# Kernel tuning notes

Measured on AMD Instinct MI355X. Metric: run time of the kernel, lower is better.

## Reference

```python
"""Hybrid bidirectional encoder trunk (Hymba-style parallel head groups), DEPTH layers,
applied with the same weights to two request groups.

Each layer: [macaron half-step SwiGLU FFN] -> [parallel mixer: windowed GQA attention with
per-head sink logits || FNet 2-D Fourier mixing over channel groups] -> [macaron half-step SwiGLU FFN].
Every sub-layer: sandwich RMSNorm (pre and post) with adaLN shift/scale/gate from the conditioning c.

Inputs:  x_prompt (BATCH, SEQ, D_MODEL), x_sample (DEC_BATCH, DEC_SEQ, D_MODEL),
         c_prompt (BATCH, D_MODEL), c_sample (DEC_BATCH, D_MODEL), weights stacked over DEPTH.
Outputs: (y_prompt (BATCH, SEQ, D_MODEL), y_sample (DEC_BATCH, DEC_SEQ, D_MODEL)).
"""
import jax, jax.numpy as jnp
from jax import lax

D_MODEL = 2048
BATCH = 1
SEQ = 8192
DEPTH = 2
DEC_BATCH = 4
DEC_SEQ = 8192

MIX_WIDTH = D_MODEL
HEAD_DIM = 128
ATTN_WIDTH = MIX_WIDTH // 2
N_Q_HEADS = ATTN_WIDTH // HEAD_DIM
N_KV_HEADS = 2
Q_PER_KV = N_Q_HEADS // N_KV_HEADS
KV_WIDTH = N_KV_HEADS * HEAD_DIM
FOURIER_WIDTH = MIX_WIDTH - ATTN_WIDTH
N_FOURIER_GROUPS = 8
FOURIER_GROUP_DIM = FOURIER_WIDTH // N_FOURIER_GROUPS
IN_PROJ_WIDTH = ATTN_WIDTH + 2 * KV_WIDTH + FOURIER_WIDTH
WINDOW = 128
BLOCK = 128
ROPE_THETA = 10000.0
D_FF = 5632
N_SUBLAYERS = 3
N_MOD = 3
RMS_EPS = 1e-6
MOD_SCALE = 0.1
NEG_INF = -1e30


def rms_norm(x, g):
    xf = x.astype(jnp.float32)
    y = xf * lax.rsqrt(jnp.mean(xf * xf, axis=-1, keepdims=True) + RMS_EPS)
    return (y * g.astype(jnp.float32)).astype(x.dtype)


def rope_tables(seq_len):
    inv_freq = ROPE_THETA ** (-jnp.arange(0, HEAD_DIM, 2, dtype=jnp.float32) / HEAD_DIM)
    ang = jnp.arange(seq_len, dtype=jnp.float32)[:, None] * inv_freq[None, :]
    return jnp.cos(ang), jnp.sin(ang)


def apply_rope(t, cos, sin):
    tf = t.astype(jnp.float32)
    t1, t2 = tf[..., : HEAD_DIM // 2], tf[..., HEAD_DIM // 2:]
    c = cos[None, :, None, :]
    s = sin[None, :, None, :]
    return jnp.concatenate([t1 * c - t2 * s, t1 * s + t2 * c], axis=-1).astype(t.dtype)


def band_mask(seq_len):
    nb = seq_len // BLOCK
    n = jnp.arange(nb)[:, None, None]
    i = jnp.arange(BLOCK)[None, :, None]
    j = jnp.arange(3 * BLOCK)[None, None, :]
    qpos = n * BLOCK + i
    kpos = (n - 1) * BLOCK + j
    return (jnp.abs(qpos - kpos) <= WINDOW) & (kpos >= 0) & (kpos < seq_len)


def windowed_gqa_attention(q, k, v, sink, cos, sin, mask):
    B, S, _ = q.shape
    nb = S // BLOCK
    q = apply_rope(q.reshape(B, S, N_Q_HEADS, HEAD_DIM), cos, sin)
    k = apply_rope(k.reshape(B, S, N_KV_HEADS, HEAD_DIM), cos, sin)
    v = v.reshape(B, S, N_KV_HEADS, HEAD_DIM)
    qb = q.reshape(B, nb, BLOCK, N_KV_HEADS, Q_PER_KV, HEAD_DIM)

    def band(t):
        tp = jnp.pad(t, ((0, 0), (BLOCK, BLOCK), (0, 0), (0, 0)))
        tp = tp.reshape(B, nb + 2, BLOCK, N_KV_HEADS, HEAD_DIM)
        return jnp.concatenate([tp[:, :-2], tp[:, 1:-1], tp[:, 2:]], axis=2)

    kb, vb = band(k), band(v)
    scores = jnp.einsum('bnqhgd,bnkhd->bnhgqk', qb, kb,
                        preferred_element_type=jnp.float32) * (HEAD_DIM ** -0.5)
    scores = jnp.where(mask[None, :, None, None], scores, NEG_INF)
    sink_l = sink.astype(jnp.float32).reshape(1, 1, N_KV_HEADS, Q_PER_KV, 1, 1)
    m = jnp.maximum(jnp.max(scores, axis=-1, keepdims=True), sink_l)
    p = jnp.exp(scores - m)
    probs = p / (jnp.sum(p, axis=-1, keepdims=True) + jnp.exp(sink_l - m))
    out = jnp.einsum('bnhgqk,bnkhd->bnqhgd', probs.astype(v.dtype), vb)
    return out.reshape(B, S, ATTN_WIDTH)


def fourier_mix(u, w_lin):
    B, S, _ = u.shape
    ug = u.reshape(B, S, N_FOURIER_GROUPS, FOURIER_GROUP_DIM).astype(jnp.float32)
    f = jnp.fft.fft2(ug, axes=(1, 3), norm='ortho').real.astype(u.dtype)
    out = jnp.einsum('bsgc,gce->bsge', f, w_lin)
    return out.reshape(B, S, FOURIER_WIDTH)


def swiglu(h, w_gate, w_up, w_down):
    return (jax.nn.silu(h @ w_gate) * (h @ w_up)) @ w_down


def encoder_trunk(x, c, w_mod, b_mod, pre_g, post_g, ffn_w_gate, ffn_w_up, ffn_w_down,
                  w_in, attn_sink, fourier_w, branch_g, w_out):
    B, S, D = x.shape
    cos, sin = rope_tables(S)
    mask = band_mask(S)
    c_act = jax.nn.silu(c)
    for l in range(DEPTH):
        mod = (c_act @ w_mod[l] + b_mod[l]).reshape(B, N_SUBLAYERS, N_MOD, D)

        def pre(xx, j):
            shift = mod[:, j, 0][:, None, :]
            scale = mod[:, j, 1][:, None, :]
            return rms_norm(xx, pre_g[l, j]) * (1.0 + scale) + shift

        def post(xx, y, j, weight):
            gate = mod[:, j, 2][:, None, :]
            return xx + weight * (1.0 + gate) * rms_norm(y, post_g[l, j])

        h = pre(x, 0)
        x = post(x, swiglu(h, ffn_w_gate[l, 0], ffn_w_up[l, 0], ffn_w_down[l, 0]), 0, 0.5)

        h = pre(x, 1)
        proj = h @ w_in[l]
        q = proj[..., :ATTN_WIDTH]
        k = proj[..., ATTN_WIDTH:ATTN_WIDTH + KV_WIDTH]
        v = proj[..., ATTN_WIDTH + KV_WIDTH:ATTN_WIDTH + 2 * KV_WIDTH]
        u = proj[..., ATTN_WIDTH + 2 * KV_WIDTH:]
        a_out = rms_norm(windowed_gqa_attention(q, k, v, attn_sink[l], cos, sin, mask), branch_g[l, 0])
        f_out = rms_norm(fourier_mix(u, fourier_w[l]), branch_g[l, 1])
        y = jnp.concatenate([a_out, f_out], axis=-1) @ w_out[l]
        x = post(x, y, 1, 1.0)

        h = pre(x, 2)
        x = post(x, swiglu(h, ffn_w_gate[l, 1], ffn_w_up[l, 1], ffn_w_down[l, 1]), 2, 0.5)
    return x


def setup_inputs(seed: int = 0) -> dict:
    key = jax.random.key(seed)
    ks = jax.random.split(key, 18)
    f32 = jnp.float32

    def nrm(k, shape, scale):
        return jax.random.normal(k, shape, f32) * scale

    return {
        "x_prompt": nrm(ks[0], (BATCH, SEQ, D_MODEL), 1.0),
        "x_sample": nrm(ks[1], (DEC_BATCH, DEC_SEQ, D_MODEL), 1.0),
        "c_prompt": nrm(ks[2], (BATCH, D_MODEL), 1.0),
        "c_sample": nrm(ks[3], (DEC_BATCH, D_MODEL), 1.0),
        "w_mod": nrm(ks[4], (DEPTH, D_MODEL, N_SUBLAYERS * N_MOD * D_MODEL), MOD_SCALE * D_MODEL ** -0.5),
        "b_mod": nrm(ks[5], (DEPTH, N_SUBLAYERS * N_MOD * D_MODEL), 0.01),
        "pre_g": 1.0 + nrm(ks[6], (DEPTH, N_SUBLAYERS, D_MODEL), 0.05),
        "post_g": 1.0 + nrm(ks[7], (DEPTH, N_SUBLAYERS, D_MODEL), 0.05),
        "ffn_w_gate": nrm(ks[8], (DEPTH, 2, D_MODEL, D_FF), D_MODEL ** -0.5),
        "ffn_w_up": nrm(ks[9], (DEPTH, 2, D_MODEL, D_FF), D_MODEL ** -0.5),
        "ffn_w_down": nrm(ks[10], (DEPTH, 2, D_FF, D_MODEL), D_FF ** -0.5),
        "w_in": nrm(ks[11], (DEPTH, D_MODEL, IN_PROJ_WIDTH), D_MODEL ** -0.5),
        "attn_sink": nrm(ks[12], (DEPTH, N_Q_HEADS), 0.5),
        "fourier_w": nrm(ks[13], (DEPTH, N_FOURIER_GROUPS, FOURIER_GROUP_DIM, FOURIER_GROUP_DIM), FOURIER_GROUP_DIM ** -0.5),
        "branch_g": 1.0 + nrm(ks[14], (DEPTH, 2, ATTN_WIDTH), 0.05),
        "w_out": nrm(ks[15], (DEPTH, MIX_WIDTH, D_MODEL), MIX_WIDTH ** -0.5),
    }


def reference(x_prompt, x_sample, c_prompt, c_sample, w_mod, b_mod, pre_g, post_g,
              ffn_w_gate, ffn_w_up, ffn_w_down, w_in, attn_sink, fourier_w, branch_g, w_out):
    y_prompt = encoder_trunk(x_prompt, c_prompt, w_mod, b_mod, pre_g, post_g, ffn_w_gate, ffn_w_up,
                             ffn_w_down, w_in, attn_sink, fourier_w, branch_g, w_out)
    y_sample = encoder_trunk(x_sample, c_sample, w_mod, b_mod, pre_g, post_g, ffn_w_gate, ffn_w_up,
                             ffn_w_down, w_in, attn_sink, fourier_w, branch_g, w_out)
    return (y_prompt, y_sample)
```

## Files before the change

kernel.hip:

```cpp
#include <hip/hip_runtime.h>
#include <cstdio>
#include <cstdint>

#define LAS __attribute__((address_space(3)))
#define GAS __attribute__((address_space(1)))
typedef unsigned short bf16;
typedef short bf16x8 __attribute__((ext_vector_type(8)));
typedef float f32x4 __attribute__((ext_vector_type(4)));
typedef float f32x2 __attribute__((ext_vector_type(2)));
typedef unsigned u32x4 __attribute__((ext_vector_type(4)));
typedef int i32x4 __attribute__((ext_vector_type(4)));
typedef unsigned u32x2 __attribute__((ext_vector_type(2)));
typedef GAS unsigned gu32;

constexpr int DM = 2048, SEQ = 8192, NSEQ = 5, M = NSEQ * SEQ, DFF = 5632, DEPTH = 2;
constexpr int NQ = 1024, NKV = 256, NIN = 2560, NMOD = 18432;
constexpr float RMS_EPS = 1e-6f;
constexpr float QSCALE = 0.08838834764831845f * 1.4426950408889634f;
constexpr float LOG2E = 1.4426950408889634f;
constexpr int NWAVES = 8, NTHREADS = 512;

constexpr size_t MiB = 1u << 20;
constexpr size_t WS_CTL = 0, CTL_ZERO_BYTES = 1 * MiB;
constexpr size_t WS_AMAX = 262144;
constexpr size_t WS_COEF = 1 * MiB;
constexpr size_t WS_SA = WS_COEF + 768 * 1024;
constexpr size_t WS_ROPE = 2 * MiB;
constexpr size_t WS_D1 = 6 * MiB;
constexpr size_t WS_D2 = 6 * MiB + 65536;
constexpr size_t WS_WCS = 7 * MiB;
constexpr size_t WS_W = 9 * MiB;
constexpr size_t W_GU = 0;
constexpr size_t W_D = W_GU + (size_t)2 * 11264 * 2048 * 2;
constexpr size_t W_QK = W_D + (size_t)2 * 2048 * 5632 * 2;
constexpr size_t W_V = W_QK + (size_t)2304 * 2048 * 2;
constexpr size_t W_Z = W_V + (size_t)256 * 2048 * 2;
constexpr size_t W_O = W_Z + (size_t)1024 * 2048 * 2;
constexpr size_t W_LAYER = W_O + (size_t)2048 * 2048 * 2;
static_assert(W_LAYER == 154 * MiB, "weights per layer");
constexpr size_t WS_X = WS_W + 2 * W_LAYER;
constexpr size_t WS_Y = WS_X + 160 * MiB;
constexpr size_t WS_BIG = WS_Y + 160 * MiB;
constexpr size_t WS_Q = WS_BIG, WS_KB = WS_BIG + 80 * MiB, WS_VT = WS_BIG + 100 * MiB, WS_Z1 = WS_BIG + 120 * MiB, WS_Y2 = WS_BIG + 280 * MiB, WS_U = WS_Y2;
constexpr size_t WS_END = WS_BIG + 440 * MiB;
static_assert((size_t)M * DFF * 2 == 440 * MiB && (size_t)M * DM * 2 == 160 * MiB, "sizes");

constexpr int RING_BYTES = 131072;
constexpr int LDSCTL_OFF = 147456, MISC_OFF = LDSCTL_OFF + 320, SSQ_OFF = LDSCTL_OFF + 512;
constexpr int LDS_BYTES = 147456 + 2048;

#define LDS_WAIT() asm volatile("s_waitcnt lgkmcnt(0)" ::: "memory")
#define VM_WAIT() asm volatile("s_waitcnt vmcnt(0)" ::: "memory")
__device__ __forceinline__ unsigned f2bf(float f) { unsigned u = __builtin_bit_cast(unsigned, f); return (u + 0x7fffu + ((u >> 16) & 1u)) >> 16; }
__device__ __forceinline__ unsigned pk2(float lo, float hi) { return f2bf(lo) | (f2bf(hi) << 16); }
__device__ __forceinline__ float bflo(unsigned w) { return __builtin_bit_cast(float, w << 16); }
__device__ __forceinline__ float bfhi(unsigned w) { return __builtin_bit_cast(float, w & 0xffff0000u); }
__device__ __forceinline__ unsigned cvt_pk_bf16(float lo, float hi) { unsigned r; asm volatile("v_cvt_pk_bf16_f32 %0, %1, %2" : "=v"(r) : "v"(lo), "v"(hi)); return r; }

__device__ __forceinline__ int lane_fresh() { int l; asm volatile("v_mbcnt_lo_u32_b32 %0, -1, 0\n\tv_mbcnt_hi_u32_b32 %0, -1, %0" : "=v"(l)); return l; }
__device__ __forceinline__ size_t opaque_zero() { size_t z = 0; asm volatile("" : "+s"(z)); return z; }
namespace pg8 {
constexpr int BM = 256, BK = 64, HALF = 128, HTB = HALF * BK * 2, STAGE_BYTES = 8 * HTB, NXCD = 8, WGM = 4;
__host__ __device__ __forceinline__ int lds_byte(int r, int c) { const int st = (r >> 4) * 2 + (c >> 5), rr = r & 15, cc = c & 31, ob = rr * 64 + cc * 2; return st * 1024 + (ob ^ (((ob >> 9) & 1) << 5)); }
__host__ __device__ __forceinline__ void stage_rc(int b, int& R, int& C) { const int st = b / 1024, sb = b % 1024, swz = sb ^ (((sb >> 9) & 1) << 5); R = (st >> 1) * 16 + swz / 64; C = (st & 1) * 32 + (swz % 64) / 2; }
__host__ __device__ __forceinline__ int perm32(int rho) { const int n = rho >> 4, i = rho & 15; return 8 * (i >> 2) + 4 * n + (i & 3); }

struct Unit { int pm, pn; };
struct StaticOrder {
    int nM, nN, nwg, G, c;
    __device__ void init(int Mr, int Nc, int G_, int c_) { nM = Mr / BM; nN = Nc / BM; nwg = nM * nN; G = G_; c = c_; }
    __device__ bool next(int i, Unit& u) const {
        const long L = (long)i * G + c; if (L >= nwg) return false;
        int wgid = (int)L; { const int q = nwg / NXCD, r = nwg % NXCD, xcd = wgid % NXCD, off = wgid / NXCD; wgid = (xcd < r ? xcd * (q + 1) : r * (q + 1) + (xcd - r) * q) + off; }
        const int nig = WGM * nN, gid = wgid / nig, fm = gid * WGM, gsz = (nM - fm) < WGM ? (nM - fm) : WGM;
        u.pm = fm + ((wgid % nig) % gsz); u.pn = (wgid % nig) / gsz; return true;
    }
};

struct GeoPlain {
    const char* A; const char* B; int K;
    __device__ __forceinline__ int nt() const { return K / BK; }
    __device__ __forceinline__ const char* a_base(const Unit& u) const { return A + (size_t)u.pm * BM * K * 2; }
    __device__ __forceinline__ const char* b_base(const Unit& u) const { return B + (size_t)u.pn * BM * K * 2; }
    __device__ __forceinline__ unsigned a_off(int R, int C) const { return (unsigned)(R * K + C) * 2u; }
    __device__ __forceinline__ unsigned b_off(int R, int C) const { return (unsigned)(R * K + C) * 2u; }
    __device__ __forceinline__ size_t a_hstep() const { return (size_t)HALF * K * 2; }
    __device__ __forceinline__ size_t b_hstep() const { return (size_t)HALF * K * 2; }
    __device__ __forceinline__ size_t a_kstep() const { return BK * 2; }
    __device__ __forceinline__ size_t b_kstep() const { return BK * 2; }
};
struct GeoP1 {
    const char* A; const char* B;
    __device__ __forceinline__ int nt() const { return 2; }
    __device__ __forceinline__ const char* a_base(const Unit& u) const { return A + (size_t)u.pm * 256 * 128 * 2; }
    __device__ __forceinline__ const char* b_base(const Unit& u) const { return B + ((size_t)(u.pn >> 5) * SEQ + 4 * (u.pn & 31)) * 1024 * 2 + (size_t)u.pm * 128 * 2; }
    __device__ __forceinline__ unsigned a_off(int R, int C) const { return (unsigned)(R * 128 + C) * 2u; }
    __device__ __forceinline__ unsigned b_off(int R, int C) const { return (unsigned)((128 * (R & 63) + (R >> 6)) * 1024 + C) * 2u; }
    __device__ __forceinline__ size_t a_hstep() const { return (size_t)HALF * 128 * 2; }
    __device__ __forceinline__ size_t b_hstep() const { return (size_t)2 * 1024 * 2; }
    __device__ __forceinline__ size_t a_kstep() const { return BK * 2; }
    __device__ __forceinline__ size_t b_kstep() const { return BK * 2; }
};
struct GeoP2 {
    const char* A; const char* B;
    __device__ __forceinline__ int nt() const { return 2; }
    __device__ __forceinline__ const char* a_base(const Unit&) const { return A + opaque_zero(); }
    __device__ __forceinline__ const char* b_base(const Unit& u) const { const int ep = u.pn & 63, g = (u.pn >> 6) & 7, b = u.pn >> 9; return B + ((size_t)(g * 256 + 2 * ep) * M + (size_t)b * SEQ) * 2; }
    __device__ __forceinline__ unsigned a_off(int R, int C) const { return (unsigned)(R * 128 + C) * 2u; }
    __device__ __forceinline__ unsigned b_off(int R, int C) const { return (unsigned)(R * 64 + C) * 2u; }
    __device__ __forceinline__ size_t a_hstep() const { return (size_t)HALF * 128 * 2; }
    __device__ __forceinline__ size_t b_hstep() const { return (size_t)M * 2; }
    __device__ __forceinline__ size_t a_kstep() const { return BK * 2; }
    __device__ __forceinline__ size_t b_kstep() const { return (size_t)128 * M * 2; }
};

struct EpiSwiGLU8;
template <class E> struct AccT { using T = f32x4; static constexpr bool I8 = false; };
template <> struct AccT<EpiSwiGLU8> { using T = i32x4; static constexpr bool I8 = true; };
template <class Epi, class Geo>
__device__ __forceinline__ void gemm_phase(LAS unsigned char* lds, const int wid_in, const Geo geo, const StaticOrder& S, const Epi& E) {
    int wid = wid_in; asm volatile("" : "+s"(wid));
    const int lane = lane_fresh(), tid = wid * 64 + lane, wr = wid >> 2, wc = wid & 3, fr = lane & 15, fq = lane >> 4;
    const int nt = geo.nt();
    unsigned voffA[2], voffB[2];
#pragma unroll
    for (int i = 0; i < 2; ++i) { int R, C; stage_rc(tid * 16 + i * 8192, R, C); const int Rb = (R & ~31) + perm32(R & 31);
        voffA[i] = geo.a_off(R, C); voffB[i] = geo.b_off(Rb, C); }
    const size_t kstepA = geo.a_kstep(), kstepB = geo.b_kstep(), hstepA = geo.a_hstep(), hstepB = geo.b_hstep();
    const unsigned ldsw = (unsigned)wid * 1024u;
    const int aoff = lds_byte(wr * 64 + fr, fq * 8), boff = lds_byte(wc * 32 + fr, fq * 8);
#define PG8_SA(b, h) (((b) * 2 + (h)) * HTB)
#define PG8_SB(b, h) ((4 + (b) * 2 + (h)) * HTB)
#define PG8_STAGE(bufoff, gbase, voff) do { _Pragma("unroll") for (int _i = 0; _i < 2; ++_i) \
        __builtin_amdgcn_global_load_lds((const unsigned*)((const char*)(gbase) + (voff)[_i]), (LAS unsigned*)(lds + (bufoff) + ldsw + _i * 8192), 16, 0, 0); } while (0)
#define PG8_LDA(dst, b, h) do { _Pragma("unroll") for (int m = 0; m < 4; ++m) _Pragma("unroll") for (int k = 0; k < 2; ++k) dst[m][k] = *(const LAS bf16x8*)(lds + PG8_SA(b, h) + aoff + m * 2048 + k * 1024); } while (0)
#define PG8_LDB(dst, b, h) do { _Pragma("unroll") for (int n = 0; n < 2; ++n) _Pragma("unroll") for (int k = 0; k < 2; ++k) dst[n][k] = *(const LAS bf16x8*)(lds + PG8_SB(b, h) + boff + n * 2048 + k * 1024); } while (0)
#define PG8_MMA(ai, bj, At, Bt) do { if constexpr ((ai) == 1 && Epi::SKIP_AI1) break; __builtin_amdgcn_s_setprio(1); _Pragma("unroll") for (int m = 0; m < 4; ++m) _Pragma("unroll") for (int n = 0; n < 2; ++n) _Pragma("unroll") for (int k = 0; k < 2; ++k) \
        { if constexpr (AccT<Epi>::I8) acc[ai][bj][m][n] = __builtin_amdgcn_mfma_i32_16x16x64_i8(__builtin_bit_cast(i32x4, Bt[n][k]), __builtin_bit_cast(i32x4, At[m][k]), acc[ai][bj][m][n], 0, 0, 0); \
          else acc[ai][bj][m][n] = __builtin_amdgcn_mfma_f32_16x16x32_bf16(Bt[n][k], At[m][k], acc[ai][bj][m][n], 0, 0, 0); } __builtin_amdgcn_s_setprio(0); } while (0)
#define PG8_WAIT_V(n) asm volatile("s_waitcnt vmcnt(" #n ")" ::: "memory")
#define PG8_WAIT_L(n) asm volatile("s_waitcnt lgkmcnt(" #n ")" ::: "memory")
#define PG8_BAR __builtin_amdgcn_s_barrier()
#define PG8_SCHED __builtin_amdgcn_sched_barrier(0)
    Unit cur, nxt; int ui = 0;
    if (!S.next(0, cur)) return;
    typedef typename AccT<Epi>::T acc_t;
    acc_t acc[2][2][4][2];
#pragma unroll
    for (int a = 0; a < 2; ++a)
#pragma unroll
        for (int b = 0; b < 2; ++b)
#pragma unroll
            for (int m = 0; m < 4; ++m)
#pragma unroll
                for (int n = 0; n < 2; ++n) acc[a][b][m][n] = (acc_t){0, 0, 0, 0};
    bf16x8 At[4][2], B0[2][2], B1[2][2];
    const char* cA = geo.a_base(cur); const char* cB = geo.b_base(cur);
    PG8_STAGE(PG8_SB(0, 0), cB, voffB); PG8_STAGE(PG8_SB(0, 1), cB + hstepB, voffB); PG8_STAGE(PG8_SA(0, 0), cA, voffA); PG8_STAGE(PG8_SA(0, 1), cA + hstepA, voffA);
    if (wr == 1) PG8_BAR;
    PG8_WAIT_V(2); PG8_BAR;
    PG8_STAGE(PG8_SB(1, 0), cB + kstepB, voffB); PG8_STAGE(PG8_SA(1, 0), cA + kstepA, voffA); PG8_STAGE(PG8_SB(1, 1), cB + hstepB + kstepB, voffB);
    PG8_WAIT_V(6); PG8_BAR;
    for (;;) {
        const bool has_next = S.next(ui + 1, nxt);
        const char* nA = has_next ? geo.a_base(nxt) : cA; const char* nB = has_next ? geo.b_base(nxt) : cB;
        for (int t = 0; t < nt; t += 2) {
            const bool last = (t == nt - 2);
            if constexpr (AccT<Epi>::I8) { if (t == 0) E.stage(lds + RING_BYTES + (ui & 1) * 2048 + wid * 256, cur, wid, lane_fresh()); }
            const char* a1 = cA + (size_t)(t + 1) * kstepA;
            const char* a2 = last ? nA : cA + (size_t)(t + 2) * kstepA; const char* b2 = last ? nB : cB + (size_t)(t + 2) * kstepB;
            const char* a3 = a2 + kstepA; const char* b3 = b2 + kstepB;
            PG8_LDB(B0, 0, 0); PG8_LDB(B1, 0, 1); PG8_SCHED; PG8_LDA(At, 0, 0); PG8_STAGE(PG8_SA(1, 1), a1 + hstepA, voffA);
            PG8_WAIT_V(8); PG8_WAIT_L(0); PG8_BAR; PG8_MMA(0, 0, At, B0); PG8_MMA(0, 1, At, B1); PG8_BAR; PG8_SCHED;
            PG8_LDA(At, 0, 1); PG8_STAGE(PG8_SB(0, 0), b2, voffB); PG8_STAGE(PG8_SB(0, 1), b2 + hstepB, voffB); PG8_STAGE(PG8_SA(0, 0), a2, voffA);
            PG8_WAIT_V(8); PG8_WAIT_L(0); PG8_BAR; PG8_MMA(1, 0, At, B0); PG8_MMA(1, 1, At, B1); PG8_BAR; PG8_SCHED;
            PG8_LDB(B0, 1, 0); PG8_LDB(B1, 1, 1); PG8_SCHED; PG8_LDA(At, 1, 0); PG8_STAGE(PG8_SA(0, 1), a2 + hstepA, voffA);
            PG8_WAIT_V(8); PG8_WAIT_L(0); PG8_BAR; PG8_MMA(0, 0, At, B0); PG8_MMA(0, 1, At, B1); PG8_BAR; PG8_SCHED;
            PG8_LDA(At, 1, 1); PG8_STAGE(PG8_SB(1, 0), b3, voffB); PG8_STAGE(PG8_SB(1, 1), b3 + hstepB, voffB); PG8_STAGE(PG8_SA(1, 0), a3, voffA);
            PG8_WAIT_V(8); PG8_WAIT_L(0); PG8_BAR; PG8_MMA(1, 0, At, B0); PG8_MMA(1, 1, At, B1); PG8_BAR; PG8_SCHED;
        }
        if (wr == 0) PG8_BAR;
        { const int le = lane_fresh();
          if constexpr (AccT<Epi>::I8) E(acc, cur, wr, wc, le & 15, le >> 4, (const LAS float*)(lds + RING_BYTES + (ui & 1) * 2048));
          else E(acc, cur, wr, wc, le & 15, le >> 4); }
        if (!has_next) break;
#pragma unroll
        for (int a = 0; a < 2; ++a)
#pragma unroll
            for (int b = 0; b < 2; ++b)
#pragma unroll
                for (int m = 0; m < 4; ++m)
#pragma unroll
                    for (int n = 0; n < 2; ++n) acc[a][b][m][n] = (acc_t){0, 0, 0, 0};
        cur = nxt; cA = nA; cB = nB; ++ui;
        if (wr == 1) PG8_BAR;
    }
    PG8_WAIT_V(0);
    PG8_BAR;
#undef PG8_SA
#undef PG8_SB
#undef PG8_STAGE
#undef PG8_LDA
#undef PG8_LDB
#undef PG8_MMA
#undef PG8_WAIT_V
#undef PG8_WAIT_L
#undef PG8_BAR
#undef PG8_SCHED
}

struct EpiBf16 {
    static constexpr bool SKIP_AI1 = false;
    bf16* O; size_t ldc;
    __device__ __forceinline__ void operator()(const f32x4 (&acc)[2][2][4][2], const Unit& u, int wr, int wc, int fr, int fq) const {
        const int row0 = u.pm * BM + wr * 64 + fr, col0 = u.pn * BM + wc * 32 + 8 * fq;
#pragma unroll
        for (int ai = 0; ai < 2; ++ai)
#pragma unroll
            for (int m = 0; m < 4; ++m) { bf16* rowp = O + (size_t)(row0 + ai * HALF + m * 16) * ldc + col0;
#pragma unroll
                for (int bj = 0; bj < 2; ++bj) { const f32x4 v0 = acc[ai][bj][m][0], v1 = acc[ai][bj][m][1];
                    u32x4 w; w.x = cvt_pk_bf16(v0[0], v0[1]); w.y = cvt_pk_bf16(v0[2], v0[3]); w.z = cvt_pk_bf16(v1[0], v1[1]); w.w = cvt_pk_bf16(v1[2], v1[3]);
                    *(u32x4*)(rowp + bj * HALF) = w; } }
    }
};
__device__ __forceinline__ float silu_mul(float g, float u) { return g * u * __builtin_amdgcn_rcpf(1.0f + __expf(-g)); }
struct EpiSwiGLU {
    static constexpr bool SKIP_AI1 = false;
    bf16* O;
    __device__ __forceinline__ void operator()(const f32x4 (&acc)[2][2][4][2], const Unit& u, int wr, int wc, int fr, int fq) const {
        const int row0 = u.pm * BM + wr * 64 + fr, col0 = u.pn * HALF + wc * 32 + 8 * fq;
#pragma unroll
        for (int ai = 0; ai < 2; ++ai)
#pragma unroll
            for (int m = 0; m < 4; ++m) { bf16* rowp = O + (size_t)(row0 + ai * HALF + m * 16) * DFF + col0;
                const f32x4 g0 = acc[ai][0][m][0], g1 = acc[ai][0][m][1], u0 = acc[ai][1][m][0], u1 = acc[ai][1][m][1];
                u32x4 w; w.x = cvt_pk_bf16(silu_mul(g0[0], u0[0]), silu_mul(g0[1], u0[1])); w.y = cvt_pk_bf16(silu_mul(g0[2], u0[2]), silu_mul(g0[3], u0[3]));
                w.z = cvt_pk_bf16(silu_mul(g1[0], u1[0]), silu_mul(g1[1], u1[1])); w.w = cvt_pk_bf16(silu_mul(g1[2], u1[2]), silu_mul(g1[3], u1[3]));
                *(u32x4*)rowp = w; }
    }
};
struct EpiSwiGLU8 {
    static constexpr bool SKIP_AI1 = false;
    bf16* O; const float* SA; const unsigned* AM;
    __device__ __forceinline__ void stage(LAS unsigned char* dst, const Unit& u, int wid, int lane) const {
        const unsigned* g = (wid < 4) ? (const unsigned*)SA + u.pm * BM + wid * 64 + lane : AM + u.pn * BM + (wid - 4) * 64 + lane;
        __builtin_amdgcn_global_load_lds(g, (LAS unsigned*)dst, 4, 0, 0);
    }
    __device__ __forceinline__ void operator()(const i32x4 (&acc)[2][2][4][2], const Unit& u, int wr, int wc, int fr, int fq, const LAS float* sl) const {
        const int row0 = u.pm * BM + wr * 64 + fr, col0 = u.pn * HALF + wc * 32 + 8 * fq;
        f32x4 sg[2], su[2]; float sa[2][4];
#pragma unroll
        for (int n = 0; n < 2; ++n) { sg[n] = *(const LAS f32x4*)(sl + 256 + wc * 32 + 8 * fq + 4 * n); su[n] = *(const LAS f32x4*)(sl + 256 + HALF + wc * 32 + 8 * fq + 4 * n); }
#pragma unroll
        for (int ai = 0; ai < 2; ++ai)
#pragma unroll
            for (int m = 0; m < 4; ++m) sa[ai][m] = sl[wr * 64 + fr + ai * HALF + m * 16];
#pragma unroll
        for (int n = 0; n < 2; ++n) { sg[n] *= (1.0f / 127.0f); su[n] *= (1.0f / 127.0f); }
#pragma unroll
        for (int ai = 0; ai < 2; ++ai)
#pragma unroll
            for (int m = 0; m < 4; ++m) { bf16* rowp = O + (size_t)(row0 + ai * HALF + m * 16) * DFF + col0; const float s = sa[ai][m];
                const f32x4 g0 = __builtin_convertvector(acc[ai][0][m][0], f32x4) * (sg[0] * s), g1 = __builtin_convertvector(acc[ai][0][m][1], f32x4) * (sg[1] * s);
                const f32x4 u0 = __builtin_convertvector(acc[ai][1][m][0], f32x4) * (su[0] * s), u1 = __builtin_convertvector(acc[ai][1][m][1], f32x4) * (su[1] * s);
                u32x4 w; w.x = cvt_pk_bf16(silu_mul(g0[0], u0[0]), silu_mul(g0[1], u0[1])); w.y = cvt_pk_bf16(silu_mul(g0[2], u0[2]), silu_mul(g0[3], u0[3]));
                w.z = cvt_pk_bf16(silu_mul(g1[0], u1[0]), silu_mul(g1[1], u1[1])); w.w = cvt_pk_bf16(silu_mul(g1[2], u1[2]), silu_mul(g1[3], u1[3]));
                *(u32x4*)rowp = w; }
    }
};
struct EpiRope {
    static constexpr bool SKIP_AI1 = false;
    static constexpr bool HOOK = false;
    bf16* Q; bf16* KB; const float* COS; const float* SIN; bf16* U;
    __device__ __forceinline__ void operator()(const f32x4 (&acc)[2][2][4][2], const Unit& u, int wr, int wc, int fr, int fq) const {
        if (u.pn >= 5) {
            const int row0u = u.pm * BM + wr * 64 + fr, col0 = (u.pn - 5) * BM + wc * 32 + 8 * fq;
#pragma unroll
            for (int ai = 0; ai < 2; ++ai)
#pragma unroll
                for (int m = 0; m < 4; ++m) { bf16* rowp = U + (size_t)(row0u + ai * HALF + m * 16) * 1024 + col0;
#pragma unroll
                    for (int bj = 0; bj < 2; ++bj) { const f32x4 v0 = acc[ai][bj][m][0], v1 = acc[ai][bj][m][1];
                        u32x4 w; w.x = cvt_pk_bf16(v0[0], v0[1]); w.y = cvt_pk_bf16(v0[2], v0[3]); w.z = cvt_pk_bf16(v1[0], v1[1]); w.w = cvt_pk_bf16(v1[2], v1[3]);
                        *(u32x4*)(rowp + bj * HALF) = w; } }
            return;
        }
        const int row0 = u.pm * BM + wr * 64 + fr, hsel = wc >> 1, d0 = 32 * (wc & 1) + 8 * fq;
        const bool isq = u.pn < 4; const float sc = isq ? QSCALE : 1.0f;
        bf16* base = isq ? Q + (2 * u.pn + hsel) * 128 + d0 : KB + hsel * 128 + d0; const size_t ld = isq ? NQ : NKV;
#pragma unroll
        for (int ai = 0; ai < 2; ++ai) {
            f32x4 c0[4], c1[4], s0[4], s1[4];
#pragma unroll
            for (int m = 0; m < 4; ++m) { const int pos = (row0 + ai * HALF + m * 16) & (SEQ - 1);
                c0[m] = *(const f32x4*)(COS + pos * 64 + d0); c1[m] = *(const f32x4*)(COS + pos * 64 + d0 + 4); s0[m] = *(const f32x4*)(SIN + pos * 64 + d0); s1[m] = *(const f32x4*)(SIN + pos * 64 + d0 + 4); }
            u32x4 w1[4], w2[4];
#pragma unroll
            for (int m = 0; m < 4; ++m) {
                const f32x4 a0 = acc[ai][0][m][0], a1 = acc[ai][0][m][1], b0 = acc[ai][1][m][0], b1 = acc[ai][1][m][1];
                const f32x4 o10 = (a0 * c0[m] - b0 * s0[m]) * sc, o11 = (a1 * c1[m] - b1 * s1[m]) * sc, o20 = (a0 * s0[m] + b0 * c0[m]) * sc, o21 = (a1 * s1[m] + b1 * c1[m]) * sc;
                w1[m].x = cvt_pk_bf16(o10[0], o10[1]); w1[m].y = cvt_pk_bf16(o10[2], o10[3]); w1[m].z = cvt_pk_bf16(o11[0], o11[1]); w1[m].w = cvt_pk_bf16(o11[2], o11[3]);
                w2[m].x = cvt_pk_bf16(o20[0], o20[1]); w2[m].y = cvt_pk_bf16(o20[2], o20[3]); w2[m].z = cvt_pk_bf16(o21[0], o21[1]); w2[m].w = cvt_pk_bf16(o21[2], o21[3]); }
#pragma unroll
            for (int m = 0; m < 4; ++m) { bf16* rp = base + (size_t)(row0 + ai * HALF + m * 16) * ld; *(u32x4*)rp = w1[m]; *(u32x4*)(rp + 64) = w2[m]; }
        }
    }
};
struct EpiTwiddle {
    static constexpr bool SKIP_AI1 = false;
    bf16* Y2;
    __device__ __forceinline__ void operator()(const f32x4 (&acc)[2][2][4][2], const Unit& u, int wr, int wc, int fr, int fq) const {
        if (wr != 0) return;
        int zz = 0; asm volatile("" : "+v"(zz));
        const int ep = u.pn & 63, g = (u.pn >> 6) & 7, b = u.pn >> 9, s20 = wc * 32 + 8 * fq + zz;
#pragma unroll
        for (int m = 0; m < 4; ++m) { const int k1 = 16 * m + fr;
#pragma unroll
            for (int bj = 0; bj < 2; ++bj) { const int e = 2 * ep + bj; bf16* rp = Y2 + ((size_t)((b * 64 + k1) * 8 + g) * 128 + e) * 256 + s20;
                float re[8], im[8];
#pragma unroll
                for (int n = 0; n < 2; ++n)
#pragma unroll
                    for (int i = 0; i < 4; ++i) { const int s2 = s20 + 4 * n + i; const float fr_ = (float)((k1 * s2) & 8191) * (1.0f / 8192.0f);
                        const float ct = __builtin_amdgcn_cosf(fr_), st = __builtin_amdgcn_sinf(fr_); const float yr = acc[0][bj][m][n][i], yi = acc[1][bj][m][n][i];
                        re[4 * n + i] = yr * ct + yi * st; im[4 * n + i] = yi * ct - yr * st; }
                u32x4 w1, w2; w1.x = cvt_pk_bf16(re[0], re[1]); w1.y = cvt_pk_bf16(re[2], re[3]); w1.z = cvt_pk_bf16(re[4], re[5]); w1.w = cvt_pk_bf16(re[6], re[7]);
                w2.x = cvt_pk_bf16(im[0], im[1]); w2.y = cvt_pk_bf16(im[2], im[3]); w2.z = cvt_pk_bf16(im[4], im[5]); w2.w = cvt_pk_bf16(im[6], im[7]);
                *(u32x4*)rp = w1; *(u32x4*)(rp + 128) = w2; } }
    }
};
struct EpiDftOut {
    static constexpr bool SKIP_AI1 = true;
    bf16* MIX;
    __device__ __forceinline__ void operator()(const f32x4 (&acc)[2][2][4][2], const Unit& u, int wr, int wc, int fr, int fq) const {
        const int gp = u.pn & 3, k1 = (u.pn >> 2) & 63, b = u.pn >> 8;
#pragma unroll
        for (int m = 0; m < 4; ++m) { const int k2 = 64 * wr + 16 * m + fr; bf16* rp = MIX + (size_t)(b * SEQ + k1 + 64 * k2) * DM + 1024 + gp * 256 + wc * 32 + 8 * fq;
#pragma unroll
            for (int bj = 0; bj < 2; ++bj) { const f32x4 v0 = acc[0][bj][m][0], v1 = acc[0][bj][m][1];
                u32x4 w; w.x = cvt_pk_bf16(v0[0], v0[1]); w.y = cvt_pk_bf16(v0[2], v0[3]); w.z = cvt_pk_bf16(v1[0], v1[1]); w.w = cvt_pk_bf16(v1[2], v1[3]);
                *(u32x4*)(rp + bj * 128) = w; } }
    }
};
}

#define XB_TMO      128
#define XB_XCNT(j)  (256  + 64 * (j))
#define XB_XSUB(j)  (1280 + 64 * (j))
#define XB_XGEN(j)  (2304 + 64 * (j))
#define XB_TOP      3328
#define XB_TOPGEN   3392
#define XCD_BAR_WORDS 3456
#define XB_SPIN_CAP (1u << 18)
__device__ __forceinline__ unsigned xb_ld(unsigned* p)              { return __hip_atomic_load(p, __ATOMIC_RELAXED, __HIP_MEMORY_SCOPE_AGENT); }
__device__ __forceinline__ unsigned xb_add(unsigned* p, unsigned v) { return __hip_atomic_fetch_add(p, v, __ATOMIC_RELAXED, __HIP_MEMORY_SCOPE_AGENT); }
__device__ __forceinline__ unsigned xb_xcc_id() { return (unsigned)__builtin_amdgcn_s_getreg((3 << 11) | 20) & 0xFu; }
#define XB_SPIN(cond, bar) do { unsigned _sp = 0; while (cond) { __builtin_amdgcn_s_sleep(1); \
    if ((++_sp & 255u) == 0u) { if (xb_ld(&(bar)[XB_TMO])) break; if (_sp > XB_SPIN_CAP) { atomicAdd(&(bar)[XB_TMO], 1u); break; } } } } while (0)
struct XcdBarrier { unsigned* bar; unsigned x; volatile LAS unsigned* st; };
__device__ __forceinline__ XcdBarrier xcd_barrier_post(unsigned* bar, volatile LAS unsigned* st) {
    XcdBarrier b; b.bar = bar; b.x = xb_xcc_id(); b.st = st;
    if (threadIdx.x == 0) (void)xb_add(&bar[XB_XCNT(b.x)], 1u);
    return b;
}
__device__ __forceinline__ void xcd_barrier_complete(unsigned* bar, unsigned x, unsigned& nloc, unsigned& nx) {
    const unsigned G = gridDim.x * gridDim.y * gridDim.z;
    unsigned sum, cnt, mine, sp = 0u;
    for (;;) {
        sum = 0u; cnt = 0u; mine = 0u;
#pragma unroll
        for (unsigned j = 0; j < 16; ++j) { const unsigned c = xb_ld(&bar[XB_XCNT(j)]); sum += c; cnt += (c > 0u) ? 1u : 0u; mine = (j == x) ? c : mine; }
        if (sum == G) break;
        __builtin_amdgcn_s_sleep(1);
        if ((++sp & 255u) == 0u) { if (xb_ld(&bar[XB_TMO])) break; if (sp > XB_SPIN_CAP) { atomicAdd(&bar[XB_TMO], 1u); break; } }
    }
    nloc = mine > 0u ? mine : 1u; nx = cnt > 0u ? cnt : 1u;
}
__device__ __forceinline__ void xcd_barrier(const XcdBarrier& b, const bool leader) {
    asm volatile("s_waitcnt vmcnt(0)" ::: "memory");
    __syncthreads();
    if (leader) {
        unsigned* bar = b.bar;
        __builtin_amdgcn_s_waitcnt(0);
        unsigned nloc = b.st[0], nx = b.st[1];
        if (nloc == 0u) { xcd_barrier_complete(bar, b.x, nloc, nx); b.st[0] = nloc; b.st[1] = nx; }
        const unsigned old = xb_add(&bar[XB_XSUB(b.x)], 1u);
        const unsigned gen = old / nloc;
        if (old + 1u == (gen + 1u) * nloc) {
            __builtin_amdgcn_fence(__ATOMIC_RELEASE, "agent");
            asm volatile("s_waitcnt vmcnt(0)" ::: "memory");
            const unsigned og = xb_add(&bar[XB_TOP], 1u);
            const unsigned tg = og / nx;
            if (og + 1u == (tg + 1u) * nx) xb_add(&bar[XB_TOPGEN], 1u);
            else XB_SPIN(xb_ld(&bar[XB_TOPGEN]) == tg, bar);
            __builtin_amdgcn_fence(__ATOMIC_ACQUIRE, "agent");
            xb_add(&bar[XB_XGEN(b.x)], 1u);
            asm volatile("s_waitcnt vmcnt(0)" ::: "memory");
        } else {
            XB_SPIN(xb_ld(&bar[XB_XGEN(b.x)]) == gen, bar);
            __builtin_amdgcn_fence(__ATOMIC_ACQUIRE, "agent");
            asm volatile("s_waitcnt vmcnt(0)" ::: "memory");
        }
    }
    __syncthreads();
}

struct Args { const float* in[16]; float* out; unsigned char* ws; };
struct Frame {
    LAS unsigned char* lds; int tid, lane, wave, G, bid;
// ... 286 lines not shown
            const int chunk = slot ^ ((((row >> 3) & 3) << 2) | (row & 3)); const int key = k0 + row; const bool ok = key >= 0 && key < SEQ;
            const bf16* src = ok ? KB + (tok0 + key) * NKV + hkk * 128 + chunk * 8 : ZERO;
            __builtin_amdgcn_global_load_lds((const unsigned*)src, (LAS unsigned*)(F.lds + 1024 * j), 16, 0, 0);
        } }
        bf16x8 qfs[2][4];
        { const int ln = lane_fresh(), c = ln & 15, q = ln >> 4;
#pragma unroll
          for (int qt = 0; qt < 2; ++qt)
#pragma unroll
            for (int ks = 0; ks < 4; ++ks) qfs[qt][ks] = *(const bf16x8*)(Q + (tok0 + q0 + 16 * qt + c) * NQ + h * 128 + 32 * ks + 8 * q); }
        VM_WAIT(); __syncthreads();
        bf16x8 pf[2][9]; float inv[2];
#pragma unroll
        for (int qt = 0; qt < 2; ++qt) {
            const int ln = lane_fresh(), c = ln & 15, q = ln >> 4;
            const LAS unsigned char* Kl = F.lds + hk * 73728 + (8 * (c >> 2) + (c & 3)) * 256;
            int xoff[4];
#pragma unroll
            for (int ks = 0; ks < 4; ++ks) xoff[ks] = ((4 * ks + q) ^ c) << 4;
            bf16x8 qf[4];
#pragma unroll
            for (int ks = 0; ks < 4; ++ks) qf[ks] = qfs[qt][ks];
            f32x4 s[9][2];
            bf16x8 kfa[4], kfb[4];
#define ATT_LDK(dst, T) do { _Pragma("unroll") for (int ks = 0; ks < 4; ++ks) dst[ks] = *(const LAS bf16x8*)(Kl + (32 * ((T) >> 1) + 4 * ((T) & 1)) * 256 + xoff[ks]); } while (0)
#define ATT_MMK(src, T) do { f32x4 a0 = (f32x4){0.f, 0.f, 0.f, 0.f}; _Pragma("unroll") for (int ks = 0; ks < 4; ++ks) a0 = __builtin_amdgcn_mfma_f32_16x16x32_bf16(src[ks], qf[ks], a0, 0, 0, 0); s[(T) >> 1][(T) & 1] = a0; } while (0)
            ATT_LDK(kfa, 0);
#pragma unroll
            for (int T = 0; T < 18; T += 2) {
                ATT_LDK(kfb, T + 1);
                __builtin_amdgcn_sched_barrier(0);
                ATT_MMK(kfa, T);
                if (T + 2 < 18) ATT_LDK(kfa, T + 2);
                __builtin_amdgcn_sched_barrier(0);
                ATT_MMK(kfb, T + 1);
            }
#undef ATT_LDK
#undef ATT_MMK
            const int qpos = q0 + 16 * qt + c; float mx = -1e30f;
            const bool edge = (k0 < 0) || (k0 + 288 > SEQ);
#pragma unroll
            for (int G = 0; G < 9; ++G) {
                if (G == 0 || G == 8 || edge) {
#pragma unroll
                    for (int tt = 0; tt < 2; ++tt)
#pragma unroll
                        for (int r = 0; r < 4; ++r) { const int kpos = k0 + 32 * G + 8 * q + 4 * tt + r; const int d = qpos - kpos;
                            const bool ok = (d <= 128) && (d >= -128) && (kpos >= 0) && (kpos < SEQ); const float v = ok ? s[G][tt][r] : -1e30f; s[G][tt][r] = v; mx = fmaxf(mx, v); }
                } else {
#pragma unroll
                    for (int tt = 0; tt < 2; ++tt)
#pragma unroll
                        for (int r = 0; r < 4; ++r) mx = fmaxf(mx, s[G][tt][r]);
                }
            }
            mx = fmaxf(mx, shfl_xor_l(mx, 16, ln)); mx = fmaxf(mx, shfl_xor_l(mx, 32, ln)); mx = fmaxf(mx, sinkl);
            float lsum = 0.f;
#pragma unroll
            for (int G = 0; G < 9; ++G) { float p[8];
#pragma unroll
                for (int tt = 0; tt < 2; ++tt)
#pragma unroll
                    for (int r = 0; r < 4; ++r) { p[4 * tt + r] = __builtin_amdgcn_exp2f(s[G][tt][r] - mx); lsum += p[4 * tt + r]; }
                u32x4 pw; pw.x = cvt_pk_bf16(p[0], p[1]); pw.y = cvt_pk_bf16(p[2], p[3]); pw.z = cvt_pk_bf16(p[4], p[5]); pw.w = cvt_pk_bf16(p[6], p[7]);
                pf[qt][G] = __builtin_bit_cast(bf16x8, pw); }
            lsum += shfl_xor_l(lsum, 16, ln); lsum += shfl_xor_l(lsum, 32, ln); lsum += __builtin_amdgcn_exp2f(sinkl - mx);
            inv[qt] = 1.0f / lsum;
        }
        __syncthreads();
        { const int ln = lane_fresh();
#pragma unroll 2
        for (int j = F.wave; j < 144; j += 8) {
            const int p = 64 * j + ln, hkk = p >= 4608 ? 1 : 0, pr = p - hkk * 4608, d = pr / 36, c1 = pr - d * 36;
            const int ch = c1 ^ ((d >> 2) & 3); const int tok = k0 + 8 * ch; const bool ok = tok >= 0 && tok < SEQ;
            const bf16* src = ok ? VT + (size_t)(hkk * 128 + d) * M + tok0 + tok : ZERO;
            __builtin_amdgcn_global_load_lds((const unsigned*)src, (LAS unsigned*)(F.lds + 1024 * j), 16, 0, 0);
        } }
        VM_WAIT(); __syncthreads();
        f32x4 o0[8], o1[8];
#pragma unroll
        for (int dt = 0; dt < 8; ++dt) { o0[dt] = (f32x4){0.f, 0.f, 0.f, 0.f}; o1[dt] = (f32x4){0.f, 0.f, 0.f, 0.f}; }
        {
            const int ln = lane_fresh(), c = ln & 15, q = ln >> 4;
            const LAS unsigned char* Vl = F.lds + hk * 73728 + c * 576 + ((q ^ (c >> 2)) << 4);
            bf16x8 vfa[4], vfb[4];
#define ATT_LDV(dst, H) do { _Pragma("unroll") for (int dd = 0; dd < 4; ++dd) dst[dd] = *(const LAS bf16x8*)(Vl + (4 * ((H) & 1) + dd) * 9216 + ((H) >> 1) * 64); } while (0)
#define ATT_MMV(src, H) do { _Pragma("unroll") for (int dd = 0; dd < 4; ++dd) { o0[4 * ((H) & 1) + dd] = __builtin_amdgcn_mfma_f32_16x16x32_bf16(src[dd], pf[0][(H) >> 1], o0[4 * ((H) & 1) + dd], 0, 0, 0); \
        o1[4 * ((H) & 1) + dd] = __builtin_amdgcn_mfma_f32_16x16x32_bf16(src[dd], pf[1][(H) >> 1], o1[4 * ((H) & 1) + dd], 0, 0, 0); } } while (0)
            ATT_LDV(vfa, 0);
#pragma unroll
            for (int H = 0; H < 18; H += 2) {
                ATT_LDV(vfb, H + 1);
                __builtin_amdgcn_sched_barrier(0);
                ATT_MMV(vfa, H);
                if (H + 2 < 18) ATT_LDV(vfa, H + 2);
                __builtin_amdgcn_sched_barrier(0);
                ATT_MMV(vfb, H + 1);
            }
#undef ATT_LDV
#undef ATT_MMV
        }
        const int ln = lane_fresh(), c = ln & 15, q = ln >> 4;
        const float* ga = F.branch_g + (size_t)(l * 2) * 1024 + h * 128 + 4 * q;
        float ss0 = 0.f, ss1 = 0.f;
#pragma unroll
        for (int dt = 0; dt < 8; ++dt) { o0[dt] = o0[dt] * inv[0]; o1[dt] = o1[dt] * inv[1];
            ss0 += (o0[dt][0] * o0[dt][0] + o0[dt][1] * o0[dt][1]) + (o0[dt][2] * o0[dt][2] + o0[dt][3] * o0[dt][3]);
            ss1 += (o1[dt][0] * o1[dt][0] + o1[dt][1] * o1[dt][1]) + (o1[dt][2] * o1[dt][2] + o1[dt][3] * o1[dt][3]); }
        ss0 += shfl_xor_l(ss0, 16, ln); ss0 += shfl_xor_l(ss0, 32, ln); ss1 += shfl_xor_l(ss1, 16, ln); ss1 += shfl_xor_l(ss1, 32, ln);
        if (q == 0) { ssq[h * 32 + c] = ss0; ssq[h * 32 + 16 + c] = ss1; }
        f32x4 gv[8];
#pragma unroll
        for (int dt = 0; dt < 8; ++dt) gv[dt] = *(const f32x4*)(ga + 16 * dt);
        LDS_WAIT(); __syncthreads();
        float t0 = 0.f, t1 = 0.f;
#pragma unroll
        for (int w = 0; w < 8; ++w) { t0 += ssq[w * 32 + c]; t1 += ssq[w * 32 + 16 + c]; }
        const float r0 = 1.0f / sqrtf(t0 * (1.0f / 1024.0f) + RMS_EPS), r1 = 1.0f / sqrtf(t1 * (1.0f / 1024.0f) + RMS_EPS);
        bf16* op = MIX + (tok0 + q0 + c) * DM + h * 128 + 4 * q;
#pragma unroll
        for (int dt = 0; dt < 8; ++dt) { const f32x4 g = gv[dt]; const f32x4 v0 = o0[dt] * r0 * g, v1 = o1[dt] * r1 * g;
            u32x2 w0, w1; w0.x = pk2(v0[0], v0[1]); w0.y = pk2(v0[2], v0[3]); w1.x = pk2(v1[0], v1[1]); w1.y = pk2(v1[2], v1[3]);
            *(u32x2*)(op + 16 * dt) = w0; *(u32x2*)(op + (size_t)16 * DM + 16 * dt) = w1; }
        LDS_WAIT();
    }
    VM_WAIT(); __syncthreads();
}

__global__ void __launch_bounds__(NTHREADS, 2) fwd_kernel(Args args) {
    extern __shared__ __attribute__((aligned(16))) unsigned char lds_raw[];
    Frame F;
    F.lds = (LAS unsigned char*)lds_raw;
    F.tid = threadIdx.x; F.lane = F.tid & 63; F.wave = __builtin_amdgcn_readfirstlane(F.tid >> 6); F.G = gridDim.x; F.bid = blockIdx.x;
    F.x_prompt = args.in[0]; F.x_sample = args.in[1]; F.c_prompt = args.in[2]; F.c_sample = args.in[3]; F.w_mod = args.in[4]; F.b_mod = args.in[5]; F.pre_g = args.in[6]; F.post_g = args.in[7];
    F.w_gate = args.in[8]; F.w_up = args.in[9]; F.w_down = args.in[10]; F.w_in = args.in[11]; F.sink = args.in[12]; F.four_w = args.in[13]; F.branch_g = args.in[14]; F.w_out = args.in[15];
    F.OUT = args.out; F.HB = (bf16*)args.out; F.ws = args.ws; F.XB = (bf16*)(args.ws + WS_X);
    volatile LAS unsigned* MISC = (volatile LAS unsigned*)(F.lds + MISC_OFF);
    for (int u = F.tid; u < (LDS_BYTES - LDSCTL_OFF) / 4; u += NTHREADS) ((LAS unsigned*)(F.lds + LDSCTL_OFF))[u] = 0u;
    __syncthreads();
    (void)xcd_barrier_post((unsigned*)(F.ws + WS_CTL) + 4096, MISC + 8);
#define GRID_BAR() do { XcdBarrier b2_; b2_.bar = (unsigned*)(args.ws + opaque_zero()) + 4096; b2_.x = xb_xcc_id(); b2_.st = (volatile LAS unsigned*)(F.lds + MISC_OFF) + 8; xcd_barrier(b2_, F.wave == 0 && lane_fresh() == 0); } while (0)

    p0a(F);
    GRID_BAR();
    p0b_quant(F);
    norm_phase(F, true, false, 0, true, 0, true);
    GRID_BAR();

    for (int hs = 0; hs < 2 * DEPTH; ++hs) {
        const int l = hs >> 1, fi = hs & 1;
        F.ws = args.ws + opaque_zero(); { int b_ = blockIdx.x, g_ = gridDim.x; asm volatile("" : "+s"(b_), "+s"(g_)); F.bid = b_; F.G = g_; }
        {
            pg8::GeoPlain geo{(const char*)F.HB, (const char*)wptr(F, l, W_GU) + (size_t)fi * 11264 * 2048, DM / 2};
            pg8::StaticOrder S; S.init(M, 11264, F.G, F.bid);
            pg8::EpiSwiGLU8 E{(bf16*)(F.ws + WS_BIG), (const float*)(F.ws + WS_SA), (const unsigned*)(F.ws + WS_AMAX) + (size_t)(l * 2 + fi) * 11264};
            pg8::gemm_phase(F.lds, F.wave, geo, S, E);
        }
        GRID_BAR();
        {
            pg8::GeoPlain geo{(const char*)(F.ws + WS_BIG), (const char*)(wptr(F, l, W_D) + (size_t)fi * 2048 * 5632), DFF};
            pg8::StaticOrder S; S.init(M, DM, F.G, F.bid);
            pg8::EpiBf16 E{(bf16*)(F.ws + WS_Y), (size_t)DM};
            pg8::gemm_phase(F.lds, F.wave, geo, S, E);
        }
        GRID_BAR();
        if (fi == 0) {
            norm_phase(F, false, true, l * 3 + 0, true, l * 3 + 1, false);
            GRID_BAR();
            {
                pg8::GeoPlain geo{(const char*)F.HB, (const char*)wptr(F, l, W_QK), DM};
                pg8::StaticOrder S; S.init(M, 2304, F.G, F.bid);
                pg8::EpiRope E{(bf16*)(F.ws + WS_Q), (bf16*)(F.ws + WS_KB), (const float*)(F.ws + WS_ROPE), (const float*)(F.ws + WS_ROPE + 2 * MiB), (bf16*)(F.ws + WS_U)};
                pg8::gemm_phase(F.lds, F.wave, geo, S, E);
            }
            {
                pg8::GeoPlain geo{(const char*)wptr(F, l, W_V), (const char*)F.HB, DM};
                pg8::StaticOrder S; S.init(256, M, F.G, (F.bid + 96) % F.G);
                pg8::EpiBf16 E{(bf16*)(F.ws + WS_VT), (size_t)M};
                pg8::gemm_phase(F.lds, F.wave, geo, S, E);
            }
            GRID_BAR();
            attn_phase(F, l);
            {
                pg8::GeoP1 geo{(const char*)(F.ws + WS_WCS) + (size_t)l * 8 * 256 * 128 * 2, (const char*)(F.ws + WS_U)};
                pg8::StaticOrder S; S.init(2048, M, F.G, F.bid);
                pg8::EpiBf16 E{(bf16*)(F.ws + WS_Z1), (size_t)M};
                pg8::gemm_phase(F.lds, F.wave, geo, S, E);
            }
            GRID_BAR();
            {
                pg8::GeoP2 geo{(const char*)(F.ws + WS_D1), (const char*)(F.ws + WS_Z1)};
                pg8::StaticOrder S; S.init(256, 2560 * 256, F.G, F.bid);
                pg8::EpiTwiddle E{(bf16*)(F.ws + WS_Y2)};
                pg8::gemm_phase(F.lds, F.wave, geo, S, E);
            }
            GRID_BAR();
            {
                pg8::GeoPlain geo{(const char*)(F.ws + WS_D2), (const char*)(F.ws + WS_Y2), 256};
                pg8::StaticOrder S; S.init(256, 1280 * 256, F.G, F.bid);
                pg8::EpiDftOut E{F.HB};
                pg8::gemm_phase(F.lds, F.wave, geo, S, E);
            }
            GRID_BAR();
            mixnorm_phase(F, l);
            GRID_BAR();
            {
                pg8::GeoPlain geo{(const char*)F.HB, (const char*)wptr(F, l, W_O), DM};
                pg8::StaticOrder S; S.init(M, DM, F.G, F.bid);
                pg8::EpiBf16 E{(bf16*)(F.ws + WS_Y), (size_t)DM};
                pg8::gemm_phase(F.lds, F.wave, geo, S, E);
            }
            GRID_BAR();
            norm_phase(F, false, true, l * 3 + 1, true, l * 3 + 2, true);
            GRID_BAR();
        } else {
            const bool lastl = (hs == 2 * DEPTH - 1);
            norm_phase(F, false, true, l * 3 + 2, !lastl, (l + 1) * 3 + 0, true);
            if (!lastl) GRID_BAR();
        }
    }
}

extern "C" void kernel_launch(void* const* d_in, const int* in_sizes, int n_in, void* d_out, int out_size, void* d_ws, size_t ws_size, hipStream_t stream) {
    static int grid = 0;
    if (grid == 0) {
        if (n_in != 16 || out_size != M * DM || ws_size < WS_END) { fprintf(stderr, "kernel_launch: unexpected problem (n_in %d, out %d, ws %zu < %zu)\n", n_in, out_size, ws_size, (size_t)WS_END); grid = -1; return; }
        int dev = 0, cus = 0, per_cu = 0;
        if (hipGetDevice(&dev) != hipSuccess || hipDeviceGetAttribute(&cus, hipDeviceAttributeMultiprocessorCount, dev) != hipSuccess) { grid = -1; return; }
        if (hipFuncSetAttribute((const void*)fwd_kernel, hipFuncAttributeMaxDynamicSharedMemorySize, LDS_BYTES) != hipSuccess) { fprintf(stderr, "kernel_launch: hipFuncSetAttribute failed\n"); grid = -1; return; }
        if (hipOccupancyMaxActiveBlocksPerMultiprocessor(&per_cu, (const void*)fwd_kernel, NTHREADS, LDS_BYTES) != hipSuccess || per_cu < 1) { fprintf(stderr, "kernel_launch: occupancy query reports %d\n", per_cu); }
        (void)hipGetLastError();
        grid = cus;
    }
    if (grid < 0) return;
    if (hipMemsetAsync((char*)d_ws + WS_CTL, 0, CTL_ZERO_BYTES, stream) != hipSuccess) return;
    Args a{};
    for (int i = 0; i < 16; ++i) a.in[i] = (const float*)d_in[i];
    a.out = (float*)d_out; a.ws = (unsigned char*)d_ws;
    hipLaunchKernelGGL(fwd_kernel, dim3(grid), dim3(NTHREADS), LDS_BYTES, stream, a);
}
```

Baseline: 9.636 ms.

## Add XCD-aware column-partitioned tile order for int8 SwiGLU GEMM; drop LDS scale staging

Replaces the generic grouped tile order for the gate/up int8 GEMM with a hard-coded order that assigns weight column tiles to specific XCDs. Each XCD's L2 then keeps a stable subset of the B matrix while walking row panels. The change also removes the LDS staging of per-row and per-column dequant scales and reads them straight from global memory in the epilogue. The order hardcodes tile counts for this shape and grid, so it depends on the grid size matching the assumed 8-XCD split.

Result: no change. 9.582 ms (-0.6%).

```diff
diff --git a/kernel.hip b/kernel.hip
--- a/kernel.hip
+++ b/kernel.hip
@@ -77,6 +77,18 @@
     }
 };
 
+struct XcdColsOrder {
+    int G, c;
+    __device__ void init(int G_, int c_) { G = G_; c = c_; }
+    __device__ bool next(int i, Unit& u) const {
+        const long L = (long)i * G + c; if (L >= 7040) return false;
+        const int xcd = (int)L & 7, off = (int)L >> 3; int p, t;
+        if ((xcd & 1) == 0) { if (off < 480) { p = off / 6; t = off % 6; } else { const int o = off - 480; p = 80 + o / 5; t = o % 5; } }
+        else { if (off < 400) { p = off / 5; t = off % 5; } else { const int o = off - 400; p = 80 + o / 6; t = o % 6; } }
+        u.pm = p; u.pn = (t < 5) ? xcd + 8 * t : 40 + (xcd >> 1); return true;
+    }
+};
+
 struct GeoPlain {
     const char* A; const char* B; int K;
     __device__ __forceinline__ int nt() const { return K / BK; }
@@ -117,8 +129,8 @@
 struct EpiSwiGLU8;
 template <class E> struct AccT { using T = f32x4; static constexpr bool I8 = false; };
 template <> struct AccT<EpiSwiGLU8> { using T = i32x4; static constexpr bool I8 = true; };
-template <class Epi, class Geo>
-__device__ __forceinline__ void gemm_phase(LAS unsigned char* lds, const int wid_in, const Geo geo, const StaticOrder& S, const Epi& E) {
+template <class Epi, class Geo, class Ord>
+__device__ __forceinline__ void gemm_phase(LAS unsigned char* lds, const int wid_in, const Geo geo, const Ord& S, const Epi& E) {
     int wid = wid_in; asm volatile("" : "+s"(wid));
     const int lane = lane_fresh(), tid = wid * 64 + lane, wr = wid >> 2, wc = wid & 3, fr = lane & 15, fq = lane >> 4;
     const int nt = geo.nt();
@@ -166,7 +178,6 @@
         const char* nA = has_next ? geo.a_base(nxt) : cA; const char* nB = has_next ? geo.b_base(nxt) : cB;
         for (int t = 0; t < nt; t += 2) {
             const bool last = (t == nt - 2);
-            if constexpr (AccT<Epi>::I8) { if (t == 0) E.stage(lds + RING_BYTES + (ui & 1) * 2048 + wid * 256, cur, wid, lane_fresh()); }
             const char* a1 = cA + (size_t)(t + 1) * kstepA;
             const char* a2 = last ? nA : cA + (size_t)(t + 2) * kstepA; const char* b2 = last ? nB : cB + (size_t)(t + 2) * kstepB;
             const char* a3 = a2 + kstepA; const char* b3 = b2 + kstepB;
@@ -180,9 +191,7 @@
             PG8_WAIT_V(8); PG8_WAIT_L(0); PG8_BAR; PG8_MMA(1, 0, At, B0); PG8_MMA(1, 1, At, B1); PG8_BAR; PG8_SCHED;
         }
         if (wr == 0) PG8_BAR;
-        { const int le = lane_fresh();
-          if constexpr (AccT<Epi>::I8) E(acc, cur, wr, wc, le & 15, le >> 4, (const LAS float*)(lds + RING_BYTES + (ui & 1) * 2048));
-          else E(acc, cur, wr, wc, le & 15, le >> 4); }
+        { const int le = lane_fresh(); E(acc, cur, wr, wc, le & 15, le >> 4); }
         if (!has_next) break;
 #pragma unroll
         for (int a = 0; a < 2; ++a)
@@ -243,19 +252,15 @@
 struct EpiSwiGLU8 {
     static constexpr bool SKIP_AI1 = false;
     bf16* O; const float* SA; const unsigned* AM;
-    __device__ __forceinline__ void stage(LAS unsigned char* dst, const Unit& u, int wid, int lane) const {
-        const unsigned* g = (wid < 4) ? (const unsigned*)SA + u.pm * BM + wid * 64 + lane : AM + u.pn * BM + (wid - 4) * 64 + lane;
-        __builtin_amdgcn_global_load_lds(g, (LAS unsigned*)dst, 4, 0, 0);
-    }
-    __device__ __forceinline__ void operator()(const i32x4 (&acc)[2][2][4][2], const Unit& u, int wr, int wc, int fr, int fq, const LAS float* sl) const {
-        const int row0 = u.pm * BM + wr * 64 + fr, col0 = u.pn * HALF + wc * 32 + 8 * fq;
+    __device__ __forceinline__ void operator()(const i32x4 (&acc)[2][2][4][2], const Unit& u, int wr, int wc, int fr, int fq) const {
+        const int row0 = u.pm * BM + wr * 64 + fr, col0 = u.pn * HALF + wc * 32 + 8 * fq, cw = u.pn * BM + wc * 32 + 8 * fq;
         f32x4 sg[2], su[2]; float sa[2][4];
 #pragma unroll
-        for (int n = 0; n < 2; ++n) { sg[n] = *(const LAS f32x4*)(sl + 256 + wc * 32 + 8 * fq + 4 * n); su[n] = *(const LAS f32x4*)(sl + 256 + HALF + wc * 32 + 8 * fq + 4 * n); }
+        for (int n = 0; n < 2; ++n) { sg[n] = __builtin_bit_cast(f32x4, *(const u32x4*)(AM + cw + 4 * n)); su[n] = __builtin_bit_cast(f32x4, *(const u32x4*)(AM + cw + HALF + 4 * n)); }
 #pragma unroll
         for (int ai = 0; ai < 2; ++ai)
 #pragma unroll
-            for (int m = 0; m < 4; ++m) sa[ai][m] = sl[wr * 64 + fr + ai * HALF + m * 16];
+            for (int m = 0; m < 4; ++m) sa[ai][m] = SA[row0 + ai * HALF + m * 16];
 #pragma unroll
         for (int n = 0; n < 2; ++n) { sg[n] *= (1.0f / 127.0f); su[n] *= (1.0f / 127.0f); }
 #pragma unroll
@@ -848,7 +853,7 @@
         F.ws = args.ws + opaque_zero(); { int b_ = blockIdx.x, g_ = gridDim.x; asm volatile("" : "+s"(b_), "+s"(g_)); F.bid = b_; F.G = g_; }
         {
             pg8::GeoPlain geo{(const char*)F.HB, (const char*)wptr(F, l, W_GU) + (size_t)fi * 11264 * 2048, DM / 2};
-            pg8::StaticOrder S; S.init(M, 11264, F.G, F.bid);
+            pg8::XcdColsOrder S; S.init(F.G, F.bid);
             pg8::EpiSwiGLU8 E{(bf16*)(F.ws + WS_BIG), (const float*)(F.ws + WS_SA), (const unsigned*)(F.ws + WS_AMAX) + (size_t)(l * 2 + fi) * 11264};
             pg8::gemm_phase(F.lds, F.wave, geo, S, E);
         }
```
